# Optimization experiments

Hardware: AMD Instinct MI355X
Metric: run time of the kernel (lower is better)

The kernel has to match this reference:

```python
"""Bidirectional hybrid encoder trunk: DEPTH interleaved layers.

Even layers use 2-D neighbourhood attention over the (ROWS x GRID_W) token grid.
Odd layers use a multi-scale centred pooling mixer (PoolFormer style).
Every layer is followed by a SwiGLU FFN and a gated per-layer input embedding
(Gemma-3n style). Pre-RMSNorm, plain residual adds, one final RMSNorm.

Inputs:  x (BATCH, SEQ, D_MODEL) float32, p (DEPTH, BATCH, SEQ, PLE_DIM) float32,
         plus per-layer parameters.
Output:  (BATCH, SEQ, D_MODEL)
"""
import jax, jax.numpy as jnp
from jax import lax

D_MODEL = 2048
BATCH = 4
SEQ = 2048
DEPTH = 4

GRID_W = 64
N_HEADS = 64
HEAD_DIM = D_MODEL // N_HEADS
WIN_H = 8
WIN_W = 16
POOL_WINDOWS = (2, 4, 8, 16)
N_GROUPS = len(POOL_WINDOWS)
GROUP_CH = D_MODEL // N_GROUPS
D_FF = ((8 * D_MODEL + 3 * 256 - 1) // (3 * 256)) * 256
PLE_DIM = 256
N_MIXERS = 2
N_ATTN = (DEPTH + 1) // 2
N_POOL = DEPTH // 2
RMS_EPS = 1e-6


def rms_norm(x, g):
    xf = x.astype(jnp.float32)
    y = xf * lax.rsqrt(jnp.mean(xf * xf, axis=-1, keepdims=True) + RMS_EPS)
    return (y * g.astype(jnp.float32)).astype(x.dtype)


def neighbourhood_attention(h, w_qkv, b_qkv, w_o, rpb):
    """2-D neighbourhood attention; h (B, S, D), rpb (H, 2*WIN_H-1, 2*WIN_W-1)."""
    B, S, _ = h.shape
    rows = S // GRID_W
    kh = min(WIN_H, rows)
    qkv = (h @ w_qkv + b_qkv).reshape(B, S, 3, N_HEADS, HEAD_DIM)
    q = qkv[:, :, 0] * (HEAD_DIM ** -0.5)
    k = qkv[:, :, 1]
    v = qkv[:, :, 2]

    qc = jnp.arange(GRID_W)[:, None]
    kc = jnp.arange(GRID_W)[None, :]
    c_start = jnp.clip(qc - WIN_W // 2, 0, GRID_W - WIN_W)
    col_mask = (kc >= c_start) & (kc < c_start + WIN_W)
    dc_idx = jnp.clip(kc - qc, -(WIN_W - 1), WIN_W - 1) + (WIN_W - 1)
    mask = jnp.broadcast_to(col_mask[:, None, :], (GRID_W, kh, GRID_W)).reshape(GRID_W, kh * GRID_W)
    neg = jnp.finfo(jnp.float32).min

    def row_block(r):
        r_start = jnp.clip(r - kh // 2, 0, rows - kh)
        qb = lax.dynamic_slice_in_dim(q, r * GRID_W, GRID_W, axis=1)
        kb = lax.dynamic_slice_in_dim(k, r_start * GRID_W, kh * GRID_W, axis=1)
        vb = lax.dynamic_slice_in_dim(v, r_start * GRID_W, kh * GRID_W, axis=1)
        dr_idx = r_start + jnp.arange(kh) - r + (WIN_H - 1)
        bias = rpb[:, dr_idx[None, :, None], dc_idx[:, None, :]]
        bias = bias.reshape(N_HEADS, GRID_W, kh * GRID_W).astype(jnp.float32)
        s = jnp.einsum('bqhd,bkhd->bhqk', qb, kb).astype(jnp.float32) + bias[None]
        s = jnp.where(mask[None, None], s, neg)
        pr = jax.nn.softmax(s, axis=-1).astype(vb.dtype)
        return jnp.einsum('bhqk,bkhd->bqhd', pr, vb)

    o = lax.map(row_block, jnp.arange(rows))
    o = jnp.transpose(o, (1, 0, 2, 3, 4)).reshape(B, S, N_HEADS * HEAD_DIM)
    return o @ w_o


def multiscale_pool(h, w_pool, scale):
    """Centred mean pooling (windows 2/4/8/16 per channel group) minus identity,
    per-group linear map, per-channel scale. h (B, S, D)."""
    B, S, D = h.shape
    hf = h.astype(jnp.float32)
    csum = jnp.concatenate([jnp.zeros((B, 1, D), jnp.float32), lax.cumsum(hf, axis=1)], axis=1)
    csum = csum.reshape(B, S + 1, N_GROUPS, GROUP_CH)
    t = jnp.arange(S)
    means = []
    for g, w in enumerate(POOL_WINDOWS):
        lo = jnp.clip(t - w // 2, 0, S)
        hi = jnp.clip(t + w - w // 2, 0, S)
        cnt = (hi - lo).astype(jnp.float32)
        cg = csum[:, :, g]
        seg = jnp.take(cg, hi, axis=1) - jnp.take(cg, lo, axis=1)
        means.append(seg / cnt[None, :, None])
    pooled = jnp.stack(means, axis=2)
    mixed = (pooled - hf.reshape(B, S, N_GROUPS, GROUP_CH)).astype(h.dtype)
    out = jnp.einsum('bsgc,gce->bsge', mixed, w_pool).reshape(B, S, D)
    return out * scale


def swiglu(h, w_gate, w_up, w_down):
    return (jax.nn.silu(h @ w_gate) * (h @ w_up)) @ w_down


def setup_inputs(seed: int = 0) -> dict:
    key = jax.random.key(seed)
    ks = jax.random.split(key, 24)
    f32 = jnp.float32
    nrm = lambda k, shape, s: jax.random.normal(k, shape, f32) * s
    gain = lambda k, shape: 1.0 + 0.01 * jax.random.normal(k, shape, f32)
    return {
        "x": nrm(ks[0], (BATCH, SEQ, D_MODEL), 1.0),
        "p": nrm(ks[1], (DEPTH, BATCH, SEQ, PLE_DIM), 1.0),
        "attn_norm_g": gain(ks[2], (N_ATTN, D_MODEL)),
        "w_qkv": nrm(ks[3], (N_ATTN, D_MODEL, 3 * D_MODEL), D_MODEL ** -0.5),
        "b_qkv": nrm(ks[4], (N_ATTN, 3 * D_MODEL), 0.01),
        "w_o": nrm(ks[5], (N_ATTN, D_MODEL, D_MODEL), D_MODEL ** -0.5),
        "rpb": nrm(ks[6], (N_ATTN, N_HEADS, 2 * WIN_H - 1, 2 * WIN_W - 1), 0.1),
        "pool_norm_g": gain(ks[7], (N_POOL, D_MODEL)),
        "w_pool": nrm(ks[8], (N_POOL, N_GROUPS, GROUP_CH, GROUP_CH), GROUP_CH ** -0.5),
        "pool_scale": 1.0 + 0.1 * jax.random.normal(ks[9], (N_POOL, D_MODEL), f32),
        "ffn_norm_g": gain(ks[10], (DEPTH, D_MODEL)),
        "w_gate": nrm(ks[11], (DEPTH, D_MODEL, D_FF), D_MODEL ** -0.5),
        "w_up": nrm(ks[12], (DEPTH, D_MODEL, D_FF), D_MODEL ** -0.5),
        "w_down": nrm(ks[13], (DEPTH, D_FF, D_MODEL), D_FF ** -0.5),
        "ple_norm_g": gain(ks[14], (DEPTH, D_MODEL)),
        "w_ple_gate": nrm(ks[15], (DEPTH, D_MODEL, D_MODEL), D_MODEL ** -0.5),
        "b_ple_gate": nrm(ks[16], (DEPTH, D_MODEL), 0.01),
        "w_ple_proj": nrm(ks[17], (DEPTH, PLE_DIM, D_MODEL), PLE_DIM ** -0.5),
        "final_norm_g": gain(ks[18], (D_MODEL,)),
    }


def reference(x, p, attn_norm_g, w_qkv, b_qkv, w_o, rpb, pool_norm_g, w_pool, pool_scale,
              ffn_norm_g, w_gate, w_up, w_down, ple_norm_g, w_ple_gate, b_ple_gate,
              w_ple_proj, final_norm_g):
    for i in range(DEPTH):
        j = i // N_MIXERS
        if i % N_MIXERS == 0:
            x = x + neighbourhood_attention(rms_norm(x, attn_norm_g[j]), w_qkv[j], b_qkv[j], w_o[j], rpb[j])
        else:
            x = x + multiscale_pool(rms_norm(x, pool_norm_g[j]), w_pool[j], pool_scale[j])
        x = x + swiglu(rms_norm(x, ffn_norm_g[i]), w_gate[i], w_up[i], w_down[i])
        gate = jax.nn.sigmoid(rms_norm(x, ple_norm_g[i]) @ w_ple_gate[i] + b_ple_gate[i])
        x = x + (p[i] @ w_ple_proj[i]) * gate
    return rms_norm(x, final_norm_g)
```

## Files before the change

kernel.hip:

```cpp
#include <hip/hip_runtime.h>
#include <hip/hip_cooperative_groups.h>
#include <cstdio>
#include <cstdint>
namespace cg = cooperative_groups;

#define LAS __attribute__((address_space(3)))
typedef unsigned short bf16_t;
typedef short bf16x8 __attribute__((ext_vector_type(8)));
typedef float f32x4 __attribute__((ext_vector_type(4)));
typedef unsigned u32x4 __attribute__((ext_vector_type(4)));
typedef unsigned u32x2 __attribute__((ext_vector_type(2)));

constexpr int D = 2048, NTOK = 8192, SEQ = 2048, DFF = 5632, PLE = 256, NH = 64, HD = 32, DEPTH = 4;
constexpr float RMS_EPS = 1e-6f;
constexpr float LOG2E = 1.4426950408889634f;
constexpr float QSCALE = 0.17677669529663687f * LOG2E;

constexpr size_t MiB = 1u << 20;
constexpr size_t WS_WQK = 0;
constexpr size_t WS_WV = WS_WQK + 32 * MiB;
constexpr size_t WS_WO = WS_WV + 16 * MiB;
constexpr size_t WS_WPOOL = WS_WO + 16 * MiB;
constexpr size_t WS_WGU = WS_WPOOL + 4 * MiB;
constexpr size_t WS_WD = WS_WGU + 176 * MiB;
constexpr size_t WS_WPG = WS_WD + 88 * MiB;
constexpr size_t WS_WPP = WS_WPG + 32 * MiB;
constexpr size_t WS_PB = WS_WPP + 4 * MiB;
constexpr size_t WS_X = WS_PB + 16 * MiB;
constexpr size_t WS_H = WS_X + 64 * MiB;
constexpr size_t WS_QK = WS_H + 32 * MiB;
constexpr size_t WS_VT = WS_QK + 64 * MiB;
constexpr size_t WS_ACT = WS_QK;
constexpr size_t WS_O = WS_VT + 32 * MiB;
constexpr size_t WS_PP = WS_O + 32 * MiB;
constexpr size_t WS_SSQ = WS_PP + 32 * MiB;
constexpr size_t WS_H2 = WS_SSQ + 1 * MiB;
constexpr size_t WS_BAR = WS_H2 + 32 * MiB;
constexpr size_t WS_END = WS_BAR + 1 * MiB;

constexpr int NWAVES = 8;
constexpr int LDS_BYTES = 147456;

__device__ __forceinline__ int tid_now(int wave_s) { int l; asm volatile("v_mbcnt_lo_u32_b32 %0, -1, 0\n\tv_mbcnt_hi_u32_b32 %0, -1, %0" : "=v"(l)); return wave_s * 64 + l; }

namespace pg8 {
constexpr int BM = 256, BK = 64, HALF = 128, HTB = HALF * BK * 2, NXCD = 8, WGM = 8;

__host__ __device__ __forceinline__ int lds_byte(int r, int c) { const int st = (r >> 4) * 2 + (c >> 5), rr = r & 15, cc = c & 31, ob = rr * 64 + cc * 2; return st * 1024 + (ob ^ (((ob >> 9) & 1) << 5)); }
__host__ __device__ __forceinline__ void stage_rc(int b, int& R, int& C) { const int st = b / 1024, sb = b % 1024, swz = sb ^ (((sb >> 9) & 1) << 5); R = (st >> 1) * 16 + swz / 64; C = (st & 1) * 32 + (swz % 64) / 2; }
__host__ __device__ __forceinline__ int perm32(int rho) { const int n = rho >> 4, i = rho & 15; return 8 * (i >> 2) + 4 * n + (i & 3); }

struct Unit { int pm, pn; };
struct Gemm { const bf16_t* A; const bf16_t* Bt; int M, N, K, lda, agrp_shift, agrp_cols; };

struct StaticOrder {
    int nM, nN, nwg, G, c;
    __device__ void init(int M, int N, int G_, int c_) { asm volatile("" : "+s"(c_)); nM = M / BM; nN = N / BM; nwg = nM * nN; G = G_; c = c_; }
    __device__ bool next(int i, Unit& u) const {
        if (c < 0) return false;
        const long L = (long)i * G + c; if (L >= nwg) return false;
        int wgid = (int)L; { const int q = nwg / NXCD, r = nwg % NXCD, xcd = wgid % NXCD, off = wgid / NXCD; wgid = (xcd < r ? xcd * (q + 1) : r * (q + 1) + (xcd - r) * q) + off; }
        const int nig = WGM * nN, gid = wgid / nig, fm = gid * WGM, gsz = (nM - fm) < WGM ? (nM - fm) : WGM;
        u.pm = fm + ((wgid % nig) % gsz); u.pn = (wgid % nig) / gsz; return true;
    }
};

__device__ __forceinline__ unsigned cvt_pk_bf16(float lo, float hi) { unsigned r; asm("v_cvt_pk_bf16_f32 %0, %1, %2" : "=v"(r) : "v"(lo), "v"(hi)); return r; }
__device__ __forceinline__ float bf_lo(unsigned w) { return __builtin_bit_cast(float, w << 16); }
__device__ __forceinline__ float bf_hi(unsigned w) { return __builtin_bit_cast(float, w & 0xffff0000u); }
typedef _Float16 h16x2 __attribute__((ext_vector_type(2)));
typedef _Float16 h16x8 __attribute__((ext_vector_type(8)));
__device__ __forceinline__ unsigned cvt_pk_f16(float lo, float hi) { const h16x2 v = {(_Float16)lo, (_Float16)hi}; return __builtin_bit_cast(unsigned, v); }
__device__ __forceinline__ float h_lo(unsigned w) { return (float)__builtin_bit_cast(_Float16, (unsigned short)(w & 0xffffu)); }
__device__ __forceinline__ float h_hi(unsigned w) { return (float)__builtin_bit_cast(_Float16, (unsigned short)(w >> 16)); }

typedef f32x4 Acc[2][2][4][2];

__device__ __forceinline__ float rms_r(float ssq) { return 1.f / sqrtf(ssq * (1.f / D) + RMS_EPS); }
__device__ __forceinline__ void ssq_add(float* p, float v) { __hip_atomic_fetch_add(p, v, __ATOMIC_RELAXED, __HIP_MEMORY_SCOPE_AGENT); }

struct EpiBf16 {
    bf16_t* O; int ldc; const float* bias; const float* ssq; int nscale_tiles; float bscale;
    __device__ __forceinline__ void operator()(const Acc& acc, const Unit& u, int wr, int wc, int fr, int fq) const {
        const int row0 = u.pm * BM + wr * 64 + fr, col0 = u.pn * BM + wc * 32 + 8 * fq;
        const float bs = (u.pn < nscale_tiles) ? bscale : 1.f;
        f32x4 bv[2][2];
#pragma unroll
        for (int bj = 0; bj < 2; ++bj)
#pragma unroll
            for (int n = 0; n < 2; ++n) bv[bj][n] = bias ? *(const f32x4*)(bias + col0 + bj * HALF + 4 * n) * bs : (f32x4){0.f, 0.f, 0.f, 0.f};
        float rrv[8];
#pragma unroll
        for (int q = 0; q < 8; ++q) rrv[q] = ssq ? ssq[row0 + (q >> 2) * HALF + (q & 3) * 16] : 0.f;
#pragma unroll
        for (int ai = 0; ai < 2; ++ai)
#pragma unroll
            for (int m = 0; m < 4; ++m) {
                const int row = row0 + ai * HALF + m * 16;
                const float rr = ssq ? rms_r(rrv[ai * 4 + m]) : 1.f;
                bf16_t* rowp = O + (size_t)row * ldc + col0;
#pragma unroll
                for (int bj = 0; bj < 2; ++bj) {
                    const f32x4 v0 = acc[ai][bj][m][0] * rr + bv[bj][0], v1 = acc[ai][bj][m][1] * rr + bv[bj][1];
                    u32x4 w; w.x = cvt_pk_bf16(v0[0], v0[1]); w.y = cvt_pk_bf16(v0[2], v0[3]); w.z = cvt_pk_bf16(v1[0], v1[1]); w.w = cvt_pk_bf16(v1[2], v1[3]);
                    *(u32x4*)(rowp + bj * HALF) = w;
                }
            }
    }
};

struct EpiVT {
    bf16_t* O; const float* bias; const float* ssq;
    __device__ __forceinline__ void operator()(const Acc& acc, const Unit& u, int wr, int wc, int fr, int fq) const {
        const int row0 = u.pm * BM + wr * 64 + fr, col0 = u.pn * BM + wc * 32 + 8 * fq;
        f32x4 rv[2][2];
#pragma unroll
// ... 74 lines not shown
                    }
                u32x4 w; w.x = cvt_pk_bf16(r[0], r[1]); w.y = cvt_pk_bf16(r[2], r[3]); w.z = cvt_pk_bf16(r[4], r[5]); w.w = cvt_pk_bf16(r[6], r[7]);
                *(u32x4*)(O + (size_t)row * DFF + col0) = w;
            }
    }
};

struct EpiPle {
    const bf16_t* xin16; bf16_t* xout16; const bf16_t* pp; const float* bias; const float* ssq_in; float* ssq_out;
    __device__ __forceinline__ void operator()(Acc& acc, const Unit& u, int wr, int wc, int fr, int fq) const {
        const int row0 = u.pm * BM + wr * 64 + fr, col0 = u.pn * BM + wc * 32 + 8 * fq;
        const size_t base = (size_t)row0 * D + col0;
        f32x4 bv[2][2];
#pragma unroll
        for (int bj = 0; bj < 2; ++bj)
#pragma unroll
            for (int n = 0; n < 2; ++n) bv[bj][n] = *(const f32x4*)(bias + col0 + bj * HALF + 4 * n);
        float rrv[8], ssv[8];
#pragma unroll
        for (int q = 0; q < 8; ++q) rrv[q] = ssq_in[row0 + (q >> 2) * HALF + (q & 3) * 16];
        u32x4 xv[2][2], pv[2][2];
#define EP_LOAD(ai, mp) _Pragma("unroll") for (int mm = 0; mm < 2; ++mm) _Pragma("unroll") for (int bj = 0; bj < 2; ++bj) { const size_t off = base + (size_t)((ai) * HALF + (2 * (mp) + mm) * 16) * D + bj * HALF; \
            xv[mm][bj] = *(const u32x4*)(xin16 + off); pv[mm][bj] = *(const u32x4*)(pp + off); }
#define EP_ADD(ai, mp) _Pragma("unroll") for (int mm = 0; mm < 2; ++mm) { const int m = 2 * (mp) + mm; const float rr = rms_r(rrv[(ai) * 4 + m]); _Pragma("unroll") for (int bj = 0; bj < 2; ++bj) { \
            const u32x4 pw = pv[mm][bj], xw = xv[mm][bj]; \
            const f32x4 p0 = {bf_lo(pw.x), bf_hi(pw.x), bf_lo(pw.y), bf_hi(pw.y)}, p1 = {bf_lo(pw.z), bf_hi(pw.z), bf_lo(pw.w), bf_hi(pw.w)}; \
            const f32x4 a0 = acc[ai][bj][m][0] * rr + bv[bj][0], a1 = acc[ai][bj][m][1] * rr + bv[bj][1]; \
            f32x4 x0 = {h_lo(xw.x), h_hi(xw.x), h_lo(xw.y), h_hi(xw.y)}, x1 = {h_lo(xw.z), h_hi(xw.z), h_lo(xw.w), h_hi(xw.w)}; \
            _Pragma("unroll") for (int j = 0; j < 4; ++j) { \
                x0[j] += p0[j] * __builtin_amdgcn_rcpf(1.f + __builtin_amdgcn_exp2f(-a0[j] * LOG2E)); \
                x1[j] += p1[j] * __builtin_amdgcn_rcpf(1.f + __builtin_amdgcn_exp2f(-a1[j] * LOG2E)); } \
            acc[ai][bj][m][0] = x0; acc[ai][bj][m][1] = x1; } }
#define EP_STORE(ai, mp) _Pragma("unroll") for (int mm = 0; mm < 2; ++mm) { const int m = 2 * (mp) + mm; float ss = 0.f; _Pragma("unroll") for (int bj = 0; bj < 2; ++bj) { \
            const f32x4 x0 = acc[ai][bj][m][0], x1 = acc[ai][bj][m][1]; \
            u32x4 w; w.x = cvt_pk_f16(x0[0], x0[1]); w.y = cvt_pk_f16(x0[2], x0[3]); w.z = cvt_pk_f16(x1[0], x1[1]); w.w = cvt_pk_f16(x1[2], x1[3]); \
            *(u32x4*)(xout16 + base + (size_t)((ai) * HALF + m * 16) * D + bj * HALF) = w; \
            ss += (x0[0] * x0[0] + x0[1] * x0[1]) + (x0[2] * x0[2] + x0[3] * x0[3]) + (x1[0] * x1[0] + x1[1] * x1[1]) + (x1[2] * x1[2] + x1[3] * x1[3]); } \
            ssv[(ai) * 4 + m] = ss; }
        EP_LOAD(0, 0); EP_ADD(0, 0); EP_LOAD(0, 1); EP_STORE(0, 0); EP_ADD(0, 1); EP_LOAD(1, 0); EP_STORE(0, 1); EP_ADD(1, 0); EP_LOAD(1, 1); EP_STORE(1, 0); EP_ADD(1, 1); EP_STORE(1, 1);
#undef EP_LOAD
#undef EP_ADD
#undef EP_STORE
#pragma unroll
        for (int q = 0; q < 8; ++q) { ssv[q] += __shfl_xor(ssv[q], 16); }
#pragma unroll
        for (int q = 0; q < 8; ++q) { ssv[q] += __shfl_xor(ssv[q], 32); }
        if (fq == 0) {
#pragma unroll
            for (int q = 0; q < 8; ++q) ssq_add(ssq_out + row0 + (q >> 2) * HALF + (q & 3) * 16, ssv[q]);
        }
    }
};

template <bool F16, class Epi>
__device__ __forceinline__ void gemm_phase(LAS unsigned char* lds, const Gemm g, const StaticOrder& S, const Epi& E, int wave_s) {
    const int tid = tid_now(wave_s);
    const int wid = __builtin_amdgcn_readfirstlane(tid >> 6), lane = tid & 63, wr = wid >> 2, wc = wid & 3, fr = lane & 15, fq = lane >> 4;
    const int K = g.K, nt = K / BK, lda = g.lda;
    unsigned voffA[2], voffB[2];
#pragma unroll
    for (int i = 0; i < 2; ++i) { int R, C; stage_rc(tid * 16 + i * 8192, R, C); const int Rb = (R & ~31) + perm32(R & 31);
        voffA[i] = (unsigned)(R * lda + C) * 2u; voffB[i] = (unsigned)(Rb * K + C) * 2u; }
    const size_t kstep = (size_t)(BK * 2);
    const size_t hstepA = (size_t)HALF * lda * 2, hstepB = (size_t)HALF * K * 2;
    const size_t tstepA = 2 * hstepA, tstepB = 2 * hstepB;
    const unsigned ldsw = (unsigned)wid * 1024u;
    const int aoff = lds_byte(wr * 64 + fr, fq * 8), boff = lds_byte(wc * 32 + fr, fq * 8);
#define PG8_SA(b, h) (((b) * 2 + (h)) * HTB)
#define PG8_SB(b, h) ((4 + (b) * 2 + (h)) * HTB)
#define PG8_STAGE(bufoff, gbase, voff) do { _Pragma("unroll") for (int _i = 0; _i < 2; ++_i) \
        __builtin_amdgcn_global_load_lds((const unsigned*)((const char*)(gbase) + (voff)[_i]), (LAS unsigned*)(lds + (bufoff) + ldsw + _i * 8192), 16, 0, 0); } while (0)
#define PG8_LDA(dst, b, h) do { _Pragma("unroll") for (int m = 0; m < 4; ++m) _Pragma("unroll") for (int k = 0; k < 2; ++k) dst[m][k] = *(const LAS bf16x8*)(lds + PG8_SA(b, h) + aoff + m * 2048 + k * 1024); } while (0)
#define PG8_LDB(dst, b, h) do { _Pragma("unroll") for (int n = 0; n < 2; ++n) _Pragma("unroll") for (int k = 0; k < 2; ++k) dst[n][k] = *(const LAS bf16x8*)(lds + PG8_SB(b, h) + boff + n * 2048 + k * 1024); } while (0)
#define PG8_MMA(ai, bj, At, Bt) do { __builtin_amdgcn_s_setprio(1); _Pragma("unroll") for (int m = 0; m < 4; ++m) _Pragma("unroll") for (int n = 0; n < 2; ++n) _Pragma("unroll") for (int k = 0; k < 2; ++k) \
        acc[ai][bj][m][n] = F16 ? __builtin_amdgcn_mfma_f32_16x16x32_f16(__builtin_bit_cast(h16x8, Bt[n][k]), __builtin_bit_cast(h16x8, At[m][k]), acc[ai][bj][m][n], 0, 0, 0) \
                                : __builtin_amdgcn_mfma_f32_16x16x32_bf16(Bt[n][k], At[m][k], acc[ai][bj][m][n], 0, 0, 0); __builtin_amdgcn_s_setprio(0); } while (0)
#define PG8_WAIT_V(n) asm volatile("s_waitcnt vmcnt(" #n ")" ::: "memory")
#define PG8_WAIT_L(n) asm volatile("s_waitcnt lgkmcnt(" #n ")" ::: "memory")
#define PG8_BAR __builtin_amdgcn_s_barrier()
#define PG8_SCHED __builtin_amdgcn_sched_barrier(0)
#define PG8_AOFF(u) ((size_t)(u).pm * tstepA + (size_t)(((u).pn >> g.agrp_shift) * g.agrp_cols) * 2)
    Unit cur, nxt; int ui = 0;
    if (!S.next(0, cur)) return;
    f32x4 acc[2][2][4][2];
#pragma unroll
    for (int a = 0; a < 2; ++a)
#pragma unroll
        for (int b = 0; b < 2; ++b)
#pragma unroll
            for (int m = 0; m < 4; ++m)
#pragma unroll
                for (int n = 0; n < 2; ++n) acc[a][b][m][n] = (f32x4){0.f, 0.f, 0.f, 0.f};
    bf16x8 At[4][2], B0[2][2], B1[2][2];
    const char* cA = (const char*)g.A + PG8_AOFF(cur); const char* cB = (const char*)g.Bt + (size_t)cur.pn * tstepB;
    PG8_STAGE(PG8_SB(0, 0), cB, voffB); PG8_STAGE(PG8_SB(0, 1), cB + hstepB, voffB); PG8_STAGE(PG8_SA(0, 0), cA, voffA); PG8_STAGE(PG8_SA(0, 1), cA + hstepA, voffA);
    if (wr == 1) PG8_BAR;
    PG8_WAIT_V(2); PG8_BAR;
    PG8_STAGE(PG8_SB(1, 0), cB + kstep, voffB); PG8_STAGE(PG8_SA(1, 0), cA + kstep, voffA); PG8_STAGE(PG8_SB(1, 1), cB + hstepB + kstep, voffB);
    PG8_WAIT_V(6); PG8_BAR;
    for (;;) {
        const bool has_next = S.next(ui + 1, nxt);
        const char* nA = has_next ? (const char*)g.A + PG8_AOFF(nxt) : cA; const char* nB = has_next ? (const char*)g.Bt + (size_t)nxt.pn * tstepB : cB;
        for (int t = 0; t < nt; t += 2) {
            const bool last = (t == nt - 2);
            const char* a1 = cA + (size_t)(t + 1) * kstep;
            const char* a2 = last ? nA : cA + (size_t)(t + 2) * kstep; const char* b2 = last ? nB : cB + (size_t)(t + 2) * kstep;
            const char* a3 = a2 + kstep; const char* b3 = b2 + kstep;
            PG8_LDB(B0, 0, 0); PG8_LDB(B1, 0, 1); PG8_SCHED; PG8_LDA(At, 0, 0); PG8_STAGE(PG8_SA(1, 1), a1 + hstepA, voffA);
// ... 39 lines not shown

__device__ __forceinline__ float wave_sum(float v) {
#pragma unroll
    for (int o = 1; o < 64; o <<= 1) v += __shfl_xor(v, o);
    return v;
}

__device__ __forceinline__ void conv_item(const float* __restrict__ W, int N, bf16_t* __restrict__ WT, int ldk, int mode, int row_off, int n_lo, int nblk,
                                          const float* __restrict__ sn, const float* __restrict__ gk, float sc, int f16, LAS float* scr, int item, int lane) {
    const int kb = item / nblk, nb = item % nblk, k0 = 64 * kb, n0 = n_lo + 32 * nb;
    const float s = sc * (sn ? sn[n0 + (lane & 31)] : 1.f);
    const float* wp = W + (size_t)(k0 + (lane >> 5)) * N + n0 + (lane & 31);
    float v[32];
#pragma unroll
    for (int i = 0; i < 32; ++i) v[i] = __builtin_nontemporal_load(wp + (size_t)(2 * i) * N);
#pragma unroll
    for (int i = 0; i < 32; ++i) scr[(2 * i + (lane >> 5)) * 33 + (lane & 31)] = v[i] * s;
    asm volatile("s_waitcnt lgkmcnt(0)" ::: "memory");
    const int c = lane & 7;
    f32x4 g0 = {1.f, 1.f, 1.f, 1.f}, g1 = g0;
    if (gk) { g0 = *(const f32x4*)(gk + k0 + 8 * c); g1 = *(const f32x4*)(gk + k0 + 8 * c + 4); }
    const int nn0 = n0 - n_lo;
    const int drow0 = (mode == 0) ? row_off + nn0 : 256 * (nn0 >> 7) + 128 * (mode - 1) + (nn0 & 127);
#pragma unroll
    for (int j = 0; j < 4; ++j) { const int n = (lane >> 3) + 8 * j; const LAS float* sp = scr + (8 * c) * 33 + n;
        const float e0 = sp[0 * 33] * g0[0], e1 = sp[1 * 33] * g0[1], e2 = sp[2 * 33] * g0[2], e3 = sp[3 * 33] * g0[3], e4 = sp[4 * 33] * g1[0], e5 = sp[5 * 33] * g1[1], e6 = sp[6 * 33] * g1[2], e7 = sp[7 * 33] * g1[3];
        u32x4 o;
        if (f16) { o.x = pg8::cvt_pk_f16(e0, e1); o.y = pg8::cvt_pk_f16(e2, e3); o.z = pg8::cvt_pk_f16(e4, e5); o.w = pg8::cvt_pk_f16(e6, e7); }
        else { o.x = cvt_pk_bf16(e0, e1); o.y = cvt_pk_bf16(e2, e3); o.z = cvt_pk_bf16(e4, e5); o.w = cvt_pk_bf16(e6, e7); }
        *(u32x4*)(WT + (size_t)(drow0 + n) * ldk + k0 + 8 * c) = o; }
    asm volatile("s_waitcnt lgkmcnt(0)" ::: "memory");
}
__device__ __forceinline__ void conv_mat(const float* W, int K, int N, bf16_t* WT, int mode, int row_off, int n_lo, int n_hi, const float* sn, const float* gk, float sc, int f16,
                                         LAS float* scr, int& rot, int gw, int NGW, int lane) {
    const int nblk = (n_hi - n_lo) >> 5, nitems = (K >> 6) * nblk;
    int it = gw - rot; if (it < 0) it += NGW;
    for (; it < nitems; it += NGW) conv_item(W, N, WT, K, mode, row_off, n_lo, nblk, sn, gk, sc, f16, scr, it, lane);
    rot = (rot + nitems) % NGW;
}

__device__ __forceinline__ void xb_ssq_phase(const float* __restrict__ x, bf16_t* __restrict__ xb, float* __restrict__ ssq, int gw, int NGW, int lane) {
    for (int m = gw; m < NTOK; m += NGW) {
        const f32x4* xr = (const f32x4*)(x + (size_t)m * D) + lane;
        f32x4 v[8]; float s = 0.f;
#pragma unroll
        for (int j = 0; j < 8; ++j) { v[j] = xr[64 * j]; s += (v[j].x * v[j].x + v[j].y * v[j].y) + (v[j].z * v[j].z + v[j].w * v[j].w); }
        s = wave_sum(s);
        u32x2* o8 = (u32x2*)(xb + (size_t)m * D) + lane;
#pragma unroll
        for (int j = 0; j < 8; ++j) { u32x2 w; w.x = pg8::cvt_pk_f16(v[j].x, v[j].y); w.y = pg8::cvt_pk_f16(v[j].z, v[j].w); o8[64 * j] = w; }
        if (lane == 0) ssq[m] = s;
    }
}
__device__ __forceinline__ void final_norm_phase(const bf16_t* __restrict__ x16, const float* __restrict__ ssq, const float* __restrict__ g, float* __restrict__ out, int gtid, int nthr) {
    for (int idx = gtid; idx < NTOK * (D / 8); idx += nthr) {
        const int row = idx >> 8, c8 = (idx & 255) * 8;
        const float r = pg8::rms_r(ssq[row]);
        const u32x4 w = ((const u32x4*)x16)[idx];
        const f32x4 g0 = *(const f32x4*)(g + c8), g1 = *(const f32x4*)(g + c8 + 4);
        f32x4* o = (f32x4*)(out + (size_t)row * D + c8);
        o[0] = (f32x4){pg8::h_lo(w.x), pg8::h_hi(w.x), pg8::h_lo(w.y), pg8::h_hi(w.y)} * r * g0;
        o[1] = (f32x4){pg8::h_lo(w.z), pg8::h_hi(w.z), pg8::h_lo(w.w), pg8::h_hi(w.w)} * r * g1;
    }
}

__device__ __forceinline__ void poolmix_phase(const bf16_t* __restrict__ XB, const float* __restrict__ ssq, const float* __restrict__ g, bf16_t* __restrict__ MX, int gtid, int nthr) {
    for (int idx = gtid; idx < NTOK * (D / 8); idx += nthr) {
        const int tg = idx >> 8, ch = (idx & 255) * 8, grp = ch >> 9, w = 2 << grp;
        const int t = tg & (SEQ - 1);
        const int lo = max(t - (w >> 1), 0), hi = min(t + w - (w >> 1), SEQ);
        float a[8];
#pragma unroll
        for (int e = 0; e < 8; ++e) a[e] = 0.f;
        const bf16_t* base = XB + (size_t)(tg - t) * D + ch;
        const float* sb = ssq + (tg - t);
        for (int tt = lo; tt < hi; ++tt) {
            const u32x4 v = *(const u32x4*)(base + (size_t)tt * D);
            const float r = pg8::rms_r(sb[tt]);
            a[0] += pg8::h_lo(v.x) * r; a[1] += pg8::h_hi(v.x) * r; a[2] += pg8::h_lo(v.y) * r; a[3] += pg8::h_hi(v.y) * r;
            a[4] += pg8::h_lo(v.z) * r; a[5] += pg8::h_hi(v.z) * r; a[6] += pg8::h_lo(v.w) * r; a[7] += pg8::h_hi(v.w) * r;
        }
        const float inv = 1.f / (float)(hi - lo), rs = pg8::rms_r(sb[t]);
        const u32x4 sv = *(const u32x4*)(base + (size_t)t * D);
        const f32x4 g0 = *(const f32x4*)(g + ch), g1 = *(const f32x4*)(g + ch + 4);
        u32x4 o;
        o.x = cvt_pk_bf16((a[0] * inv - pg8::h_lo(sv.x) * rs) * g0[0], (a[1] * inv - pg8::h_hi(sv.x) * rs) * g0[1]);
        o.y = cvt_pk_bf16((a[2] * inv - pg8::h_lo(sv.y) * rs) * g0[2], (a[3] * inv - pg8::h_hi(sv.y) * rs) * g0[3]);
        o.z = cvt_pk_bf16((a[4] * inv - pg8::h_lo(sv.z) * rs) * g1[0], (a[5] * inv - pg8::h_hi(sv.z) * rs) * g1[1]);
        o.w = cvt_pk_bf16((a[6] * inv - pg8::h_lo(sv.w) * rs) * g1[2], (a[7] * inv - pg8::h_hi(sv.w) * rs) * g1[3]);
        *(u32x4*)(MX + (size_t)tg * D + ch) = o;
    }
}

__device__ __forceinline__ f32x4 mfma16(bf16x8 a, bf16x8 b, f32x4 c) { return __builtin_amdgcn_mfma_f32_16x16x32_bf16(a, b, c, 0, 0, 0); }

constexpr int AT_K = 0, AT_V = 61440, AT_B = 122880, AT_BCOPY = 3840 + 64;

__device__ __forceinline__ void attn_qblock(const bf16x8 qf, bf16_t* __restrict__ O, LAS unsigned char* lds,
                                            size_t tok0, int r, int r_start, int il0, int j, int h, int ql, int fq) {
    const int cs = (j == 0) ? 0 : (j == 1) ? 8 : (j == 2) ? 24 : 32;
    const int qc = 16 * j + ql;
    const int c_start = min(max(qc - 8, 0), 48);
    const size_t qtok = tok0 + (size_t)r * 64 + qc;
    const int t = cs + 8 * (ql >> 2) + (ql & 3);
    const LAS unsigned char* kp = lds + AT_K + (il0 * 64 + t) * 64 + ((fq ^ ((t >> 3) & 3)) * 16);
    const int x0 = cs + 8 * fq - qc + 31;
    const LAS unsigned char* bp = lds + AT_B + (x0 & 3) * AT_BCOPY + ((r_start - r + 7) * 64 + (x0 & ~3)) * 4;
    const LAS unsigned char* vp = lds + AT_V + (il0 * 32 + ql) * 128 + ((((cs >> 3) + fq) ^ ((ql >> 1) & 7)) * 16);
    const int kc0 = cs + 8 * fq - c_start;
    f32x4 sx[8], sy[8];
#pragma unroll
    for (int i = 0; i < 8; ++i) {
        const bf16x8 kx = *(const LAS bf16x8*)(kp + i * 4096), ky = *(const LAS bf16x8*)(kp + i * 4096 + 256);
        const f32x4 z = {0.f, 0.f, 0.f, 0.f};
        sx[i] = mfma16(kx, qf, z); sy[i] = mfma16(ky, qf, z);
    }
    float mx = -INFINITY;
#pragma unroll
    for (int i = 0; i < 8; ++i) {
        const f32x4 b0 = *(const LAS f32x4*)(bp + i * 256), b1 = *(const LAS f32x4*)(bp + i * 256 + 16);
// ... 80 lines not shown
#define XB_XGEN(j)  (2304 + 64 * (j))
#define XB_TOP      3328
#define XB_TOPGEN   3392
#define XCD_BAR_WORDS 3456
#define XB_SPIN_CAP (1u << 22)
__device__ __forceinline__ unsigned xb_ld(unsigned* p)              { return __hip_atomic_load(p, __ATOMIC_RELAXED, __HIP_MEMORY_SCOPE_AGENT); }
__device__ __forceinline__ unsigned xb_add(unsigned* p, unsigned v) { return __hip_atomic_fetch_add(p, v, __ATOMIC_RELAXED, __HIP_MEMORY_SCOPE_AGENT); }
__device__ __forceinline__ unsigned xb_xcc_id() { return (unsigned)__builtin_amdgcn_s_getreg((3 << 11) | 20) & 0xFu; }
#define XB_SPIN(cond, bar) do { unsigned _sp = 0; while (cond) { __builtin_amdgcn_s_sleep(1); \
    if ((++_sp & 255u) == 0u) { if (xb_ld(&(bar)[XB_TMO])) break; if (_sp > XB_SPIN_CAP) { atomicAdd(&(bar)[XB_TMO], 1u); break; } } } } while (0)
struct XcdBarrier { unsigned* bar; unsigned x; volatile LAS unsigned* st; };
__device__ __forceinline__ void xcd_barrier_complete(unsigned* bar, unsigned x, unsigned& nloc, unsigned& nx) {
    const unsigned G = gridDim.x * gridDim.y * gridDim.z;
    unsigned sum, cnt, mine, sp = 0u;
    for (;;) {
        sum = 0u; cnt = 0u; mine = 0u;
#pragma unroll
        for (unsigned j = 0; j < 16; ++j) { const unsigned c = xb_ld(&bar[XB_XCNT(j)]); sum += c; cnt += (c > 0u) ? 1u : 0u; mine = (j == x) ? c : mine; }
        if (sum == G) break;
        __builtin_amdgcn_s_sleep(1);
        if ((++sp & 255u) == 0u) { if (xb_ld(&bar[XB_TMO])) break; if (sp > XB_SPIN_CAP) { atomicAdd(&bar[XB_TMO], 1u); break; } }
    }
    nloc = mine > 0u ? mine : 1u; nx = cnt > 0u ? cnt : 1u;
}
__device__ __forceinline__ void xcd_barrier(const XcdBarrier& b, bool tid0) {
    asm volatile("s_waitcnt vmcnt(0)" ::: "memory");
    __syncthreads();
    if (tid0) {
        unsigned* bar = b.bar;
        __builtin_amdgcn_s_waitcnt(0);
        unsigned nloc = b.st[0], nx = b.st[1];
        if (nloc == 0u) { xcd_barrier_complete(bar, b.x, nloc, nx); b.st[0] = nloc; b.st[1] = nx; }
        const unsigned old = xb_add(&bar[XB_XSUB(b.x)], 1u);
        const unsigned gen = old / nloc;
        if (old + 1u == (gen + 1u) * nloc) {
            __builtin_amdgcn_fence(__ATOMIC_RELEASE, "agent");
            asm volatile("s_waitcnt vmcnt(0)" ::: "memory");
            const unsigned og = xb_add(&bar[XB_TOP], 1u);
            const unsigned tg = og / nx;
            if (og + 1u == (tg + 1u) * nx) xb_add(&bar[XB_TOPGEN], 1u);
            else XB_SPIN(xb_ld(&bar[XB_TOPGEN]) == tg, bar);
            __builtin_amdgcn_fence(__ATOMIC_ACQUIRE, "agent");
            xb_add(&bar[XB_XGEN(b.x)], 1u);
            asm volatile("s_waitcnt vmcnt(0)" ::: "memory");
        } else {
            XB_SPIN(xb_ld(&bar[XB_XGEN(b.x)]) == gen, bar);
            __builtin_amdgcn_fence(__ATOMIC_ACQUIRE, "agent");
            asm volatile("s_waitcnt vmcnt(0)" ::: "memory");
        }
    }
    __syncthreads();
}

struct Args { const float* in[19]; float* out; unsigned char* ws; };

typedef const __attribute__((address_space(4))) Args* ArgsP;
__device__ __forceinline__ ArgsP get_args() { ArgsP p = (ArgsP)__builtin_amdgcn_kernarg_segment_ptr(); asm volatile("" : "+s"(p)); return p; }
#define WSP(off) ((bf16_t*)(A->ws + (off)))

__global__ void __launch_bounds__(NWAVES * 64, 2) fwd_megakernel(Args args_unused) {
    extern __shared__ __attribute__((aligned(16))) unsigned char lds_raw[];
    LAS unsigned char* lds = (LAS unsigned char*)lds_raw;
    cg::grid_group grid = cg::this_grid();
    const int G = gridDim.x;
    const int wave_s = __builtin_amdgcn_readfirstlane((int)threadIdx.x >> 6);
    volatile LAS unsigned* bar_st = (volatile LAS unsigned*)(lds + LDS_BYTES - 16);
    if (threadIdx.x == 0) { bar_st[0] = 0u; bar_st[1] = 0u; }
    __syncthreads();
#define GRID_BAR() do { ArgsP A_ = get_args(); XcdBarrier b_; b_.bar = (unsigned*)(A_->ws + WS_BAR); b_.x = xb_xcc_id(); b_.st = bar_st; xcd_barrier(b_, tid_now(wave_s) == 0); } while (0)
#define IDS() const int tid_ = tid_now(wave_s); const int lane = tid_ & 63, wave = wave_s; \
    const int gw = blockIdx.x * NWAVES + wave, NGW = gridDim.x * NWAVES, gtid = blockIdx.x * (NWAVES * 64) + tid_, nthr = gridDim.x * NWAVES * 64; (void)lane; (void)gw; (void)NGW; (void)gtid; (void)nthr;

    {
        ArgsP A = get_args(); IDS();
        LAS float* scr = (LAS float*)(lds + wave * 16384);
        int rot = 0;
#pragma unroll 1
        for (int j = 0; j < 2; ++j) {
            const float* wq = A->in[3] + (size_t)j * D * 3 * D; const float* ga = A->in[2] + j * D;
            conv_mat(wq, D, 3 * D, WSP(WS_WQK) + (size_t)j * 4096 * D, 0, 0, 0, 2048, nullptr, ga, QSCALE, 1, scr, rot, gw, NGW, lane);
            conv_mat(wq, D, 3 * D, WSP(WS_WQK) + (size_t)j * 4096 * D, 0, 2048, 2048, 4096, nullptr, ga, 1.f, 1, scr, rot, gw, NGW, lane);
            conv_mat(wq, D, 3 * D, WSP(WS_WV) + (size_t)j * D * D, 0, 0, 4096, 6144, nullptr, ga, 1.f, 1, scr, rot, gw, NGW, lane);
            conv_mat(A->in[5] + (size_t)j * D * D, D, D, WSP(WS_WO) + (size_t)j * D * D, 0, 0, 0, D, nullptr, nullptr, 1.f, 0, scr, rot, gw, NGW, lane);
#pragma unroll 1
            for (int gI = 0; gI < 4; ++gI)
                conv_mat(A->in[8] + ((size_t)j * 4 + gI) * 512 * 512, 512, 512, WSP(WS_WPOOL) + (size_t)j * D * 512, 0, gI * 512, 0, 512, A->in[9] + j * D + gI * 512, nullptr, 1.f, 0, scr, rot, gw, NGW, lane);
        }
#pragma unroll 1
        for (int i = 0; i < DEPTH; ++i) {
            bf16_t* wgu_t = WSP(WS_WGU) + (size_t)i * 2 * DFF * D;
            conv_mat(A->in[11] + (size_t)i * D * DFF, D, DFF, wgu_t, 1, 0, 0, DFF, nullptr, A->in[10] + i * D, 1.f, 1, scr, rot, gw, NGW, lane);
            conv_mat(A->in[12] + (size_t)i * D * DFF, D, DFF, wgu_t, 2, 0, 0, DFF, nullptr, A->in[10] + i * D, 1.f, 1, scr, rot, gw, NGW, lane);
            if (i == 0) {
                conv_mat(A->in[13] + (size_t)i * DFF * D, DFF, D, WSP(WS_WD) + (size_t)i * D * DFF, 0, 0, 0, D, nullptr, nullptr, 1.f, 0, scr, rot, gw, NGW, lane);
                conv_mat(A->in[15] + (size_t)i * D * D, D, D, WSP(WS_WPG) + (size_t)i * D * D, 0, 0, 0, D, nullptr, A->in[14] + i * D, 1.f, 1, scr, rot, gw, NGW, lane);
            }
            conv_mat(A->in[17] + (size_t)i * PLE * D, PLE, D, WSP(WS_WPP) + (size_t)i * D * PLE, 0, 0, 0, D, nullptr, nullptr, 1.f, 0, scr, rot, gw, NGW, lane);
        }
        const f32x4* p4 = (const f32x4*)A->in[1]; u32x2* pb = (u32x2*)WSP(WS_PB);
        for (int idx = gtid; idx < DEPTH * NTOK * PLE / 4; idx += nthr) {
            const f32x4 v = p4[idx]; u32x2 w; w.x = cvt_pk_bf16(v.x, v.y); w.y = cvt_pk_bf16(v.z, v.w); pb[idx] = w;
        }
        float* ssq = (float*)(A->ws + WS_SSQ);
        for (int idx = gtid; idx < 12 * NTOK; idx += nthr) ssq[NTOK + idx] = 0.f;
        if (blockIdx.x == 0) for (int idx = tid_; idx < XCD_BAR_WORDS; idx += NWAVES * 64) ((unsigned*)(A->ws + WS_BAR))[idx] = 0u;
        xb_ssq_phase(A->in[0], WSP(WS_H), ssq, gw, NGW, lane);
    }
    grid.sync();
    { ArgsP A = get_args(); if (tid_now(wave_s) == 0) (void)xb_add((unsigned*)(A->ws + WS_BAR) + XB_XCNT(xb_xcc_id()), 1u); }

#define SSQ(n) ((float*)(A->ws + WS_SSQ) + (size_t)(n) * NTOK)
#define XBCUR WSP((i & 1) ? WS_H2 : WS_H)
#define XBNXT WSP((i & 1) ? WS_H : WS_H2)
#pragma unroll 1
    for (int i = 0; i < DEPTH; ++i) {
        const int j = i >> 1;
        if ((i & 1) == 0) {
            {
                ArgsP A = get_args();
                pg8::StaticOrder S; S.init(NTOK, 4096, G, (int)blockIdx.x);
                pg8::Gemm g{XBCUR, WSP(WS_WQK) + (size_t)j * 4096 * D, NTOK, 4096, D, D, 0, 0};
                pg8::EpiBf16 E{WSP(WS_QK), 4096, A->in[4] + j * 3 * D, SSQ(3 * i), 8, QSCALE};
                pg8::gemm_phase<true>(lds, g, S, E, wave_s);
            }
            {
                ArgsP A = get_args();
                pg8::StaticOrder S; S.init(D, NTOK, G, (int)blockIdx.x);
                pg8::Gemm g{WSP(WS_WV) + (size_t)j * D * D, XBCUR, D, NTOK, D, D, 0, 0};
                pg8::EpiVT E{WSP(WS_VT), A->in[4] + j * 3 * D + 4096, SSQ(3 * i)};
                pg8::gemm_phase<true>(lds, g, S, E, wave_s);
            }
            GRID_BAR();
            { ArgsP A = get_args(); IDS(); attn_phase(WSP(WS_QK), WSP(WS_VT), A->in[6] + (size_t)j * NH * 15 * 31, WSP(WS_O), lds, tid_, wave, lane); }
            GRID_BAR();
            {
                ArgsP A = get_args();
                pg8::StaticOrder S; S.init(NTOK, D, G, (int)blockIdx.x);
                pg8::Gemm g{WSP(WS_O), WSP(WS_WO) + (size_t)j * D * D, NTOK, D, D, D, 0, 0};
                pg8::EpiResid E{XBCUR, SSQ(3 * i + 1)};
                pg8::gemm_phase<false>(lds, g, S, E, wave_s);
            }
            GRID_BAR();
        } else {
            { ArgsP A = get_args(); IDS(); poolmix_phase(XBCUR, SSQ(3 * i), A->in[7] + j * D, WSP(WS_O), gtid, nthr); }
            GRID_BAR();
            {
                ArgsP A = get_args();
                pg8::StaticOrder S; S.init(NTOK, D, G, (int)blockIdx.x);
                pg8::Gemm g{WSP(WS_O), WSP(WS_WPOOL) + (size_t)j * D * 512, NTOK, D, 512, D, 1, 512};
                pg8::EpiResid E{XBCUR, SSQ(3 * i + 1)};
                pg8::gemm_phase<false>(lds, g, S, E, wave_s);
            }
            GRID_BAR();
        }
        {
            ArgsP A = get_args();
            pg8::StaticOrder S; S.init(NTOK, 2 * DFF, G, (int)blockIdx.x);
            pg8::Gemm g{XBCUR, WSP(WS_WGU) + (size_t)i * 2 * DFF * D, NTOK, 2 * DFF, D, D, 0, 0};
            pg8::EpiGU E{WSP(WS_ACT), SSQ(3 * i + 1)};
            pg8::gemm_phase<true>(lds, g, S, E, wave_s);
        }
        {
            ArgsP A = get_args();
            pg8::StaticOrder S; S.init(NTOK, D, G / 2, (int)blockIdx.x - G / 2);
            pg8::Gemm g{WSP(WS_PB) + (size_t)i * NTOK * PLE, WSP(WS_WPP) + (size_t)i * D * PLE, NTOK, D, PLE, PLE, 0, 0};
            pg8::EpiBf16 E{WSP(WS_PP), D, nullptr, nullptr, 0, 1.f};
            pg8::gemm_phase<false>(lds, g, S, E, wave_s);
        }
        if (i + 1 < DEPTH && (int)blockIdx.x >= G / 2) {
            ArgsP A = get_args(); IDS();
            LAS float* scr = (LAS float*)(lds + wave * 16384);
            int rot = 0;
            const int hgw = ((int)blockIdx.x - G / 2) * NWAVES + wave, hNGW = (G / 2) * NWAVES, n = i + 1;
            conv_mat(A->in[13] + (size_t)n * DFF * D, DFF, D, WSP(WS_WD) + (size_t)n * D * DFF, 0, 0, 0, D, nullptr, nullptr, 1.f, 0, scr, rot, hgw, hNGW, lane);
            conv_mat(A->in[15] + (size_t)n * D * D, D, D, WSP(WS_WPG) + (size_t)n * D * D, 0, 0, 0, D, nullptr, A->in[14] + n * D, 1.f, 1, scr, rot, hgw, hNGW, lane);
        }
        GRID_BAR();
        {
            ArgsP A = get_args();
            pg8::StaticOrder S; S.init(NTOK, D, G, (int)blockIdx.x);
            pg8::Gemm g{WSP(WS_ACT), WSP(WS_WD) + (size_t)i * D * DFF, NTOK, D, DFF, DFF, 0, 0};
            pg8::EpiResid E{XBCUR, SSQ(3 * i + 2)};
            pg8::gemm_phase<false>(lds, g, S, E, wave_s);
        }
        GRID_BAR();
        {
            ArgsP A = get_args();
            pg8::StaticOrder S; S.init(NTOK, D, G, (int)blockIdx.x);
            pg8::Gemm g{XBCUR, WSP(WS_WPG) + (size_t)i * D * D, NTOK, D, D, D, 0, 0};
            pg8::EpiPle E{XBCUR, XBNXT, WSP(WS_PP), A->in[16] + i * D, SSQ(3 * i + 2), SSQ(3 * i + 3)};
            pg8::gemm_phase<true>(lds, g, S, E, wave_s);
        }
        GRID_BAR();
    }
    { ArgsP A = get_args(); IDS(); final_norm_phase(WSP(WS_H), SSQ(12), A->in[18], A->out, gtid, nthr); }
}

extern "C" void kernel_launch(void* const* d_in, const int* in_sizes, int n_in, void* d_out, int out_size, void* d_ws, size_t ws_size, hipStream_t stream) {
    static int grid = 0;
    if (grid == 0) {
        if (n_in != 19 || out_size != NTOK * D || ws_size < WS_END) { fprintf(stderr, "kernel_launch: unexpected shapes (n_in %d, out %d, ws %zu < %zu)\n", n_in, out_size, ws_size, (size_t)WS_END); grid = -1; return; }
        int dev = 0, cus = 0, per_cu = 0;
        hipGetDevice(&dev);
        hipDeviceGetAttribute(&cus, hipDeviceAttributeMultiprocessorCount, dev);
        if (hipFuncSetAttribute((const void*)fwd_megakernel, hipFuncAttributeMaxDynamicSharedMemorySize, LDS_BYTES) != hipSuccess) { fprintf(stderr, "kernel_launch: hipFuncSetAttribute failed\n"); grid = -1; return; }
        if (hipOccupancyMaxActiveBlocksPerMultiprocessor(&per_cu, (const void*)fwd_megakernel, NWAVES * 64, LDS_BYTES) != hipSuccess || per_cu < 1) { fprintf(stderr, "kernel_launch: occupancy query failed (%d)\n", per_cu); (void)hipGetLastError(); per_cu = 1; }
        grid = cus * per_cu;
    }
    if (grid < 0) return;
    Args a{};
    for (int i = 0; i < 19; ++i) a.in[i] = (const float*)d_in[i];
    a.out = (float*)d_out; a.ws = (unsigned char*)d_ws;
    void* kargs[] = {&a};
    hipError_t e = hipLaunchCooperativeKernel((const void*)fwd_megakernel, dim3(grid), dim3(NWAVES * 64), kargs, LDS_BYTES, stream);
    if (e != hipSuccess) fprintf(stderr, "cooperative launch failed: %s (grid %d)\n", hipGetErrorString(e), grid);
}
```

Measured before the change: 3.386 ms.

## Partition token rows into XCD groups and replace grid barriers with group barriers

Workgroups are split into 8 groups keyed on blockIdx modulo 8, which maps each group to one XCD. Each group owns a contiguous 1024-row slice of the tokens, and the GEMM tile order is changed so a group only computes tiles for its own rows. Row-local dependencies (FFN, PLE, pooling, final norm) then synchronise with per-group barriers instead of full grid barriers, keeping only the barriers that attention and cross-row pooling need. The activation buffer is moved to its own workspace region, which raises total workspace use. This gives up the balanced global tile scheduling and requires the grid to be a multiple of 8.

```diff
diff --git a/kernel.hip b/kernel.hip
--- a/kernel.hip
+++ b/kernel.hip
@@ -26,17 +26,16 @@
 constexpr size_t WS_WPG = WS_WD + 88 * MiB;
 constexpr size_t WS_WPP = WS_WPG + 32 * MiB;
 constexpr size_t WS_PB = WS_WPP + 4 * MiB;
-constexpr size_t WS_X = WS_PB + 16 * MiB;
-constexpr size_t WS_H = WS_X + 64 * MiB;
+constexpr size_t WS_H = WS_PB + 16 * MiB;
 constexpr size_t WS_QK = WS_H + 32 * MiB;
 constexpr size_t WS_VT = WS_QK + 64 * MiB;
-constexpr size_t WS_ACT = WS_QK;
 constexpr size_t WS_O = WS_VT + 32 * MiB;
 constexpr size_t WS_PP = WS_O + 32 * MiB;
 constexpr size_t WS_SSQ = WS_PP + 32 * MiB;
 constexpr size_t WS_H2 = WS_SSQ + 1 * MiB;
 constexpr size_t WS_BAR = WS_H2 + 32 * MiB;
-constexpr size_t WS_END = WS_BAR + 1 * MiB;
+constexpr size_t WS_ACT = WS_BAR + 1 * MiB;
+constexpr size_t WS_END = WS_ACT + 88 * MiB;
 
 constexpr int NWAVES = 8;
 constexpr int LDS_BYTES = 147456;
@@ -62,6 +61,17 @@
         int wgid = (int)L; { const int q = nwg / NXCD, r = nwg % NXCD, xcd = wgid % NXCD, off = wgid / NXCD; wgid = (xcd < r ? xcd * (q + 1) : r * (q + 1) + (xcd - r) * q) + off; }
         const int nig = WGM * nN, gid = wgid / nig, fm = gid * WGM, gsz = (nM - fm) < WGM ? (nM - fm) : WGM;
         u.pm = fm + ((wgid % nig) % gsz); u.pn = (wgid % nig) / gsz; return true;
+    }
+};
+
+struct GroupOrder {
+    int nwg, G, c, p0, mode;
+    __device__ void init(int mode_, int nOther, int G_, int c_, int grp) { asm volatile("" : "+s"(c_)); mode = mode_; nwg = 4 * nOther; G = G_; c = c_; p0 = 4 * grp; }
+    __device__ bool next(int i, Unit& u) const {
+        if (c < 0) return false;
+        const int L = i * G + c; if (L >= nwg) return false;
+        if (mode == 0) { u.pm = p0 + (L & 3); u.pn = L >> 2; } else { u.pm = L & 7; u.pn = p0 + (L >> 3); }
+        return true;
     }
 };
 
@@ -242,8 +252,8 @@
     }
 };
 
-template <bool F16, class Epi>
-__device__ __forceinline__ void gemm_phase(LAS unsigned char* lds, const Gemm g, const StaticOrder& S, const Epi& E, int wave_s) {
+template <bool F16, class Sched, class Epi>
+__device__ __forceinline__ void gemm_phase(LAS unsigned char* lds, const Gemm g, const Sched& S, const Epi& E, int wave_s) {
     const int tid = tid_now(wave_s);
     const int wid = __builtin_amdgcn_readfirstlane(tid >> 6), lane = tid & 63, wr = wid >> 2, wc = wid & 3, fr = lane & 15, fq = lane >> 4;
     const int K = g.K, nt = K / BK, lda = g.lda;
@@ -389,8 +399,8 @@
         if (lane == 0) ssq[m] = s;
     }
 }
-__device__ __forceinline__ void final_norm_phase(const bf16_t* __restrict__ x16, const float* __restrict__ ssq, const float* __restrict__ g, float* __restrict__ out, int gtid, int nthr) {
-    for (int idx = gtid; idx < NTOK * (D / 8); idx += nthr) {
+__device__ __forceinline__ void final_norm_phase(const bf16_t* __restrict__ x16, const float* __restrict__ ssq, const float* __restrict__ g, float* __restrict__ out, int row_lo, int nrows, int gtid, int nthr) {
+    for (int idx = row_lo * (D / 8) + gtid; idx < (row_lo + nrows) * (D / 8); idx += nthr) {
         const int row = idx >> 8, c8 = (idx & 255) * 8;
         const float r = pg8::rms_r(ssq[row]);
         const u32x4 w = ((const u32x4*)x16)[idx];
@@ -401,8 +411,8 @@
     }
 }
 
-__device__ __forceinline__ void poolmix_phase(const bf16_t* __restrict__ XB, const float* __restrict__ ssq, const float* __restrict__ g, bf16_t* __restrict__ MX, int gtid, int nthr) {
-    for (int idx = gtid; idx < NTOK * (D / 8); idx += nthr) {
+__device__ __forceinline__ void poolmix_phase(const bf16_t* __restrict__ XB, const float* __restrict__ ssq, const float* __restrict__ g, bf16_t* __restrict__ MX, int row_lo, int nrows, int gtid, int nthr) {
+    for (int idx = row_lo * (D / 8) + gtid; idx < (row_lo + nrows) * (D / 8); idx += nthr) {
         const int tg = idx >> 8, ch = (idx & 255) * 8, grp = ch >> 9, w = 2 << grp;
         const int t = tg & (SEQ - 1);
         const int lo = max(t - (w >> 1), 0), hi = min(t + w - (w >> 1), SEQ);
@@ -589,6 +599,23 @@
     __syncthreads();
 }
 
+__device__ __forceinline__ void group_barrier(unsigned* cnt, unsigned gsize, bool tid0) {
+    asm volatile("s_waitcnt vmcnt(0)" ::: "memory");
+    __syncthreads();
+    if (tid0) {
+        __builtin_amdgcn_s_waitcnt(0);
+        __builtin_amdgcn_fence(__ATOMIC_RELEASE, "agent");
+        asm volatile("s_waitcnt vmcnt(0)" ::: "memory");
+        const unsigned old = xb_add(cnt, 1u);
+        const unsigned target = (old / gsize + 1u) * gsize;
+        unsigned sp = 0u;
+        while (xb_ld(cnt) < target) { __builtin_amdgcn_s_sleep(1); if (++sp > XB_SPIN_CAP) break; }
+        __builtin_amdgcn_fence(__ATOMIC_ACQUIRE, "agent");
+        asm volatile("s_waitcnt vmcnt(0)" ::: "memory");
+    }
+    __syncthreads();
+}
+
 struct Args { const float* in[19]; float* out; unsigned char* ws; };
 
 typedef const __attribute__((address_space(4))) Args* ArgsP;
@@ -640,7 +667,7 @@
         }
         float* ssq = (float*)(A->ws + WS_SSQ);
         for (int idx = gtid; idx < 12 * NTOK; idx += nthr) ssq[NTOK + idx] = 0.f;
-        if (blockIdx.x == 0) for (int idx = tid_; idx < XCD_BAR_WORDS; idx += NWAVES * 64) ((unsigned*)(A->ws + WS_BAR))[idx] = 0u;
+        if (blockIdx.x == 0) for (int idx = tid_; idx < 4096 + 8 * 64; idx += NWAVES * 64) ((unsigned*)(A->ws + WS_BAR))[idx] = 0u;
         xb_ssq_phase(A->in[0], WSP(WS_H), ssq, gw, NGW, lane);
     }
     grid.sync();
@@ -649,20 +676,25 @@
 #define SSQ(n) ((float*)(A->ws + WS_SSQ) + (size_t)(n) * NTOK)
 #define XBCUR WSP((i & 1) ? WS_H2 : WS_H)
 #define XBNXT WSP((i & 1) ? WS_H : WS_H2)
+#define GRP ((int)blockIdx.x & 7)
+#define GC ((int)blockIdx.x >> 3)
+    const int GS = G >> 3;
+#define GROUP_BAR() do { ArgsP A_ = get_args(); group_barrier((unsigned*)(A_->ws + WS_BAR) + 4096 + 64 * GRP, (unsigned)GS, tid_now(wave_s) == 0); } while (0)
+#define GIDS() IDS(); const int lgtid = GC * (NWAVES * 64) + tid_, lnthr = GS * (NWAVES * 64); (void)lgtid; (void)lnthr;
 #pragma unroll 1
     for (int i = 0; i < DEPTH; ++i) {
         const int j = i >> 1;
         if ((i & 1) == 0) {
             {
                 ArgsP A = get_args();
-                pg8::StaticOrder S; S.init(NTOK, 4096, G, (int)blockIdx.x);
+                pg8::GroupOrder S; S.init(0, 4096 / 256, GS, GC, GRP);
                 pg8::Gemm g{XBCUR, WSP(WS_WQK) + (size_t)j * 4096 * D, NTOK, 4096, D, D, 0, 0};
                 pg8::EpiBf16 E{WSP(WS_QK), 4096, A->in[4] + j * 3 * D, SSQ(3 * i), 8, QSCALE};
                 pg8::gemm_phase<true>(lds, g, S, E, wave_s);
             }
             {
                 ArgsP A = get_args();
-                pg8::StaticOrder S; S.init(D, NTOK, G, (int)blockIdx.x);
+                pg8::GroupOrder S; S.init(1, D / 256, GS, GC, GRP);
                 pg8::Gemm g{WSP(WS_WV) + (size_t)j * D * D, XBCUR, D, NTOK, D, D, 0, 0};
                 pg8::EpiVT E{WSP(WS_VT), A->in[4] + j * 3 * D + 4096, SSQ(3 * i)};
                 pg8::gemm_phase<true>(lds, g, S, E, wave_s);
@@ -672,65 +704,65 @@
             GRID_BAR();
             {
                 ArgsP A = get_args();
-                pg8::StaticOrder S; S.init(NTOK, D, G, (int)blockIdx.x);
+                pg8::GroupOrder S; S.init(0, D / 256, GS, GC, GRP);
                 pg8::Gemm g{WSP(WS_O), WSP(WS_WO) + (size_t)j * D * D, NTOK, D, D, D, 0, 0};
                 pg8::EpiResid E{XBCUR, SSQ(3 * i + 1)};
                 pg8::gemm_phase<false>(lds, g, S, E, wave_s);
             }
-            GRID_BAR();
+            GROUP_BAR();
         } else {
-            { ArgsP A = get_args(); IDS(); poolmix_phase(XBCUR, SSQ(3 * i), A->in[7] + j * D, WSP(WS_O), gtid, nthr); }
+            { ArgsP A = get_args(); GIDS(); poolmix_phase(XBCUR, SSQ(3 * i), A->in[7] + j * D, WSP(WS_O), 1024 * GRP, 1024, lgtid, lnthr); }
             GRID_BAR();
             {
                 ArgsP A = get_args();
-                pg8::StaticOrder S; S.init(NTOK, D, G, (int)blockIdx.x);
+                pg8::GroupOrder S; S.init(0, D / 256, GS, GC, GRP);
                 pg8::Gemm g{WSP(WS_O), WSP(WS_WPOOL) + (size_t)j * D * 512, NTOK, D, 512, D, 1, 512};
                 pg8::EpiResid E{XBCUR, SSQ(3 * i + 1)};
                 pg8::gemm_phase<false>(lds, g, S, E, wave_s);
             }
-            GRID_BAR();
+            GROUP_BAR();
         }
         {
             ArgsP A = get_args();
-            pg8::StaticOrder S; S.init(NTOK, 2 * DFF, G, (int)blockIdx.x);
+            pg8::GroupOrder S; S.init(0, 2 * DFF / 256, GS, GC, GRP);
             pg8::Gemm g{XBCUR, WSP(WS_WGU) + (size_t)i * 2 * DFF * D, NTOK, 2 * DFF, D, D, 0, 0};
             pg8::EpiGU E{WSP(WS_ACT), SSQ(3 * i + 1)};
             pg8::gemm_phase<true>(lds, g, S, E, wave_s);
         }
         {
             ArgsP A = get_args();
-            pg8::StaticOrder S; S.init(NTOK, D, G / 2, (int)blockIdx.x - G / 2);
+            pg8::GroupOrder S; S.init(0, D / 256, GS / 2, GC - GS / 2, GRP);
             pg8::Gemm g{WSP(WS_PB) + (size_t)i * NTOK * PLE, WSP(WS_WPP) + (size_t)i * D * PLE, NTOK, D, PLE, PLE, 0, 0};
             pg8::EpiBf16 E{WSP(WS_PP), D, nullptr, nullptr, 0, 1.f};
             pg8::gemm_phase<false>(lds, g, S, E, wave_s);
         }
-        if (i + 1 < DEPTH && (int)blockIdx.x >= G / 2) {
+        if (i + 1 < DEPTH && GC >= GS / 2) {
             ArgsP A = get_args(); IDS();
             LAS float* scr = (LAS float*)(lds + wave * 16384);
             int rot = 0;
-            const int hgw = ((int)blockIdx.x - G / 2) * NWAVES + wave, hNGW = (G / 2) * NWAVES, n = i + 1;
+            const int hgw = ((GC - GS / 2) * 8 + GRP) * NWAVES + wave, hNGW = (G / 2) * NWAVES, n = i + 1;
             conv_mat(A->in[13] + (size_t)n * DFF * D, DFF, D, WSP(WS_WD) + (size_t)n * D * DFF, 0, 0, 0, D, nullptr, nullptr, 1.f, 0, scr, rot, hgw, hNGW, lane);
             conv_mat(A->in[15] + (size_t)n * D * D, D, D, WSP(WS_WPG) + (size_t)n * D * D, 0, 0, 0, D, nullptr, A->in[14] + n * D, 1.f, 1, scr, rot, hgw, hNGW, lane);
         }
-        GRID_BAR();
+        GROUP_BAR();
         {
             ArgsP A = get_args();
-            pg8::StaticOrder S; S.init(NTOK, D, G, (int)blockIdx.x);
+            pg8::GroupOrder S; S.init(0, D / 256, GS, GC, GRP);
             pg8::Gemm g{WSP(WS_ACT), WSP(WS_WD) + (size_t)i * D * DFF, NTOK, D, DFF, DFF, 0, 0};
             pg8::EpiResid E{XBCUR, SSQ(3 * i + 2)};
             pg8::gemm_phase<false>(lds, g, S, E, wave_s);
         }
-        GRID_BAR();
+        GROUP_BAR();
         {
             ArgsP A = get_args();
-            pg8::StaticOrder S; S.init(NTOK, D, G, (int)blockIdx.x);
+            pg8::GroupOrder S; S.init(0, D / 256, GS, GC, GRP);
             pg8::Gemm g{XBCUR, WSP(WS_WPG) + (size_t)i * D * D, NTOK, D, D, D, 0, 0};
             pg8::EpiPle E{XBCUR, XBNXT, WSP(WS_PP), A->in[16] + i * D, SSQ(3 * i + 2), SSQ(3 * i + 3)};
             pg8::gemm_phase<true>(lds, g, S, E, wave_s);
         }
-        GRID_BAR();
-    }
-    { ArgsP A = get_args(); IDS(); final_norm_phase(WSP(WS_H), SSQ(12), A->in[18], A->out, gtid, nthr); }
+        if ((i & 1) == 0) GRID_BAR(); else GROUP_BAR();
+    }
+    { ArgsP A = get_args(); GIDS(); final_norm_phase(WSP(WS_H), SSQ(12), A->in[18], A->out, 1024 * GRP, 1024, lgtid, lnthr); }
 }
 
 extern "C" void kernel_launch(void* const* d_in, const int* in_sizes, int n_in, void* d_out, int out_size, void* d_ws, size_t ws_size, hipStream_t stream) {
@@ -743,6 +775,7 @@
         if (hipFuncSetAttribute((const void*)fwd_megakernel, hipFuncAttributeMaxDynamicSharedMemorySize, LDS_BYTES) != hipSuccess) { fprintf(stderr, "kernel_launch: hipFuncSetAttribute failed\n"); grid = -1; return; }
         if (hipOccupancyMaxActiveBlocksPerMultiprocessor(&per_cu, (const void*)fwd_megakernel, NWAVES * 64, LDS_BYTES) != hipSuccess || per_cu < 1) { fprintf(stderr, "kernel_launch: occupancy query failed (%d)\n", per_cu); (void)hipGetLastError(); per_cu = 1; }
         grid = cus * per_cu;
+        if (grid % 8 != 0 || (NTOK / 256) % 8 != 0) { fprintf(stderr, "kernel_launch: grid %d is not a multiple of 8\n", grid); grid = -1; return; }
     }
     if (grid < 0) return;
     Args a{};
```

Measured after the change: 3.332 ms (median of 2 runs). About the same (-1.6%).
